# Kernel optimization log

Measured on AMD Instinct MI355X. Metric: run time of the kernel, lower is better.

## Reference

```python
"""Hybrid chunk-causal streaming-encoder trunk: DEPTH layers, each with
(1) an adaLN-modulated parallel-branch temporal mixer (Griffin RG-LRU recurrent
branch + multi-scale causal pooling branch, merged by per-channel sigmoid gates)
and (2) an adaLN-modulated gated MLP with a causal depthwise convolution.
A final RMSNorm closes the trunk.

Inputs:  x (BATCH, SEQ, D_MODEL) float32, c (BATCH, D_MODEL) float32,
         per-layer parameters stacked on a leading DEPTH axis.
Output:  (BATCH, SEQ, D_MODEL)
"""
import jax
import jax.numpy as jnp
from jax import lax

D_MODEL = 2048
BATCH = 2
SEQ = 4096
DEPTH = 2

D_RNN = D_MODEL
LRU_HEADS = 8
LRU_BLOCK = D_RNN // LRU_HEADS
LRU_C = 8.0
CONV_W = 4
D_POOL = D_MODEL // 2
POOL_WINDOWS = (2, 4, 8, 16)
POOL_GROUPS = len(POOL_WINDOWS)
POOL_GW = D_POOL // POOL_GROUPS
N_BRANCH = 2
D_IN = 2 * D_RNN + D_POOL + N_BRANCH * D_MODEL
D_FF = 5632
FFN_CONV_W = 3
N_ADA = 6
EPS = 1e-6


def rms_norm(x, g):
    xf = x.astype(jnp.float32)
    y = xf * lax.rsqrt(jnp.mean(xf * xf, axis=-1, keepdims=True) + EPS)
    return (y * g.astype(jnp.float32)).astype(x.dtype)


def causal_dwconv(x, w, b):
    """Causal depthwise conv over positions. x (B,S,C), w (K,C), b (C,).
    w[K-1] multiplies the current frame, w[0] the frame K-1 steps back."""
    k_w = w.shape[0]
    s = x.shape[1]
    xp = jnp.pad(x, ((0, 0), (k_w - 1, 0), (0, 0)))
    y = b
    for k in range(k_w):
        y = y + xp[:, k:k + s] * w[k]
    return y


def _lru_combine(left, right):
    a1, b1 = left
    a2, b2 = right
    return a1 * a2, a2 * b1 + b2


def rg_lru(x, wa, ba, wx, bx, lam):
    """Real-gated linear recurrent unit. x (B,S,D_RNN)."""
    bsz, s, _ = x.shape
    xh = x.reshape(bsz, s, LRU_HEADS, LRU_BLOCK)
    r = jax.nn.sigmoid((jnp.einsum('bshi,hij->bshj', xh, wa).reshape(bsz, s, D_RNN) + ba).astype(jnp.float32))
    i = jax.nn.sigmoid((jnp.einsum('bshi,hij->bshj', xh, wx).reshape(bsz, s, D_RNN) + bx).astype(jnp.float32))
    log_a = LRU_C * r * jax.nn.log_sigmoid(lam.astype(jnp.float32))
    a = jnp.exp(log_a)
    inp = jnp.sqrt(-jnp.expm1(2.0 * log_a)) * (i * x.astype(jnp.float32))
    _, h = lax.associative_scan(_lru_combine, (a, inp), axis=1)
    return h.astype(x.dtype)


def multiscale_pool(x, w, b, scale):
    """Trailing-window mean (cumulative-sum form) minus identity per channel group,
    then per-group linear map and per-channel scale. x (B,S,D_POOL)."""
    bsz, s, _ = x.shape
    xg = x.reshape(bsz, s, POOL_GROUPS, POOL_GW).astype(jnp.float32)
    pos = jnp.arange(s, dtype=jnp.float32)
    pooled = []
    for g, win in enumerate(POOL_WINDOWS):
        xi = xg[:, :, g]
        cs0 = jnp.pad(jnp.cumsum(xi, axis=1), ((0, 0), (1, 0), (0, 0)))
        upper = cs0[:, 1:]
        lower = jnp.pad(cs0[:, :s + 1 - win], ((0, 0), (win - 1, 0), (0, 0)))
        count = jnp.minimum(pos + 1.0, float(win))[None, :, None]
        pooled.append((upper - lower) / count - xi)
    p = jnp.stack(pooled, axis=2).astype(x.dtype)
    y = jnp.einsum('bsgc,gcd->bsgd', p, w).reshape(bsz, s, D_POOL) + b
    return y * scale


def setup_inputs(seed: int = 0) -> dict:
    key = jax.random.key(seed)
    ks = jax.random.split(key, 32)
    L, D = DEPTH, D_MODEL
    f32 = jnp.float32

    def nrm(k, shape, fan_in, mult=1.0):
        return jax.random.normal(k, shape, f32) * (mult * fan_in ** -0.5)

    def small(k, shape, s=0.02):
        return jax.random.normal(k, shape, f32) * s

    u = jax.random.uniform(ks[10], (L, D_RNN), f32, 0.9, 0.999)
    sig = u ** (1.0 / LRU_C)
    lam = jnp.log(sig) - jnp.log1p(-sig)

    return {
        "x": jax.random.normal(ks[0], (BATCH, SEQ, D), f32),
        "c": jax.random.normal(ks[1], (BATCH, D), f32),
        "ada_w": nrm(ks[2], (L, D, N_ADA * D), D, 0.5),
        "ada_b": small(ks[3], (L, N_ADA * D)),
        "norm_mix_g": 1.0 + small(ks[4], (L, D)),
        "w_in": nrm(ks[5], (L, D, D_IN), D),
        "b_in": small(ks[6], (L, D_IN)),
        "conv_w": nrm(ks[7], (L, CONV_W, D_RNN), CONV_W),
        "conv_b": small(ks[8], (L, D_RNN)),
        "lru_wa": nrm(ks[9], (L, LRU_HEADS, LRU_BLOCK, LRU_BLOCK), LRU_BLOCK),
        "lru_ba": small(ks[11], (L, D_RNN)),
        "lru_wx": nrm(ks[12], (L, LRU_HEADS, LRU_BLOCK, LRU_BLOCK), LRU_BLOCK),
        "lru_bx": small(ks[13], (L, D_RNN)),
        "lru_lambda": lam,
        "pool_w": nrm(ks[14], (L, POOL_GROUPS, POOL_GW, POOL_GW), POOL_GW),
        "pool_b": small(ks[15], (L, D_POOL)),
        "pool_scale": 1.0 + small(ks[16], (L, D_POOL), 0.1),
        "proj_a": nrm(ks[17], (L, D_RNN, D), D_RNN),
        "proj_b": nrm(ks[18], (L, D_POOL, D), D_POOL),
        "w_out": nrm(ks[19], (L, D, D), D),
        "norm_ffn_g": 1.0 + small(ks[20], (L, D)),
        "w_up": nrm(ks[21], (L, D, 2 * D_FF), D),
        "ffn_conv_w": nrm(ks[22], (L, FFN_CONV_W, 2 * D_FF), FFN_CONV_W),
        "ffn_conv_b": small(ks[23], (L, 2 * D_FF)),
        "w_down": nrm(ks[24], (L, D_FF, D), D_FF),
        "final_g": 1.0 + small(ks[25], (D,)),
    }


def reference(x, c, ada_w, ada_b, norm_mix_g, w_in, b_in, conv_w, conv_b,
              lru_wa, lru_ba, lru_wx, lru_bx, lru_lambda, pool_w, pool_b,
              pool_scale, proj_a, proj_b, w_out, norm_ffn_g, w_up, ffn_conv_w,
              ffn_conv_b, w_down, final_g):
    c_act = jax.nn.silu(c)
    for l in range(DEPTH):
        mod = c_act @ ada_w[l] + ada_b[l]
        sh1, sc1, gt1, sh2, sc2, gt2 = [m[:, None, :] for m in jnp.split(mod, N_ADA, axis=-1)]

        h = rms_norm(x, norm_mix_g[l]) * (1.0 + sc1) + sh1
        z = h @ w_in[l] + b_in[l]
        x_rnn, g_rnn, x_pool, g_br = jnp.split(
            z, [D_RNN, 2 * D_RNN, 2 * D_RNN + D_POOL], axis=-1)
        xr = causal_dwconv(x_rnn, conv_w[l], conv_b[l])
        ya = rg_lru(xr, lru_wa[l], lru_ba[l], lru_wx[l], lru_bx[l], lru_lambda[l])
        ya = ya * jax.nn.gelu(g_rnn)
        yb = multiscale_pool(x_pool, pool_w[l], pool_b[l], pool_scale[l])
        gate_a, gate_b = jnp.split(jax.nn.sigmoid(g_br), N_BRANCH, axis=-1)
        merged = gate_a * (ya @ proj_a[l]) + gate_b * (yb @ proj_b[l])
        x = x + gt1 * (merged @ w_out[l])

        h = rms_norm(x, norm_ffn_g[l]) * (1.0 + sc2) + sh2
        up = causal_dwconv(h @ w_up[l], ffn_conv_w[l], ffn_conv_b[l])
        u_act, u_lin = jnp.split(up, 2, axis=-1)
        x = x + gt2 * ((jax.nn.silu(u_act) * u_lin) @ w_down[l])

    return rms_norm(x, final_g)
```

## Files before the change

kernel.hip:

```cpp
#include <hip/hip_runtime.h>
#include <cstdio>
#include <cstdint>

#ifndef PROBE_PH
#define PROBE_PH -1
#endif
#ifndef P1_GEMM_WGS
#define P1_GEMM_WGS 232
#endif
#ifndef P5_GEMM_WGS
#define P5_GEMM_WGS 240
#endif
#ifndef MK_ONE_LAUNCH
#define MK_ONE_LAUNCH 1
#endif

#define GAS __attribute__((address_space(1)))
#define LAS __attribute__((address_space(3)))
typedef unsigned short bf16_t;
typedef short bf16x8 __attribute__((ext_vector_type(8)));
typedef float f32x4 __attribute__((ext_vector_type(4)));
typedef float f32x2 __attribute__((ext_vector_type(2)));
typedef unsigned u32x4 __attribute__((ext_vector_type(4)));
typedef unsigned u32x2 __attribute__((ext_vector_type(2)));
// ... 17 lines not shown
constexpr size_t WS_BIAS2 = WS_BIAS1 + (size_t)NL * NB * DIN * 4;
constexpr size_t WS_SS = WS_BIAS2 + (size_t)NL * NB * DUP * 4;
static_assert(WS_SS + 8 * (size_t)M * 4 <= 2 * MiB, "small region");
constexpr size_t WS_AGG = 2 * MiB;
constexpr size_t WS_FSS = 3 * MiB;
constexpr size_t WS_W = 4 * MiB;
constexpr size_t W_BT1 = 0, W_BTG = 36 * MiB, W_BTP = 38 * MiB, W_BT3 = 39 * MiB, W_BT4 = 51 * MiB, W_BT5 = 59 * MiB, W_BT6 = 103 * MiB, W_LAYER = 125 * MiB;
static_assert((size_t)DIN * DM * 2 == 36 * MiB && (size_t)DUP * DM * 2 == 44 * MiB && (size_t)DM * DFF * 2 == 22 * MiB, "weight sizes");
constexpr size_t WS_X = WS_W + 2 * W_LAYER;
constexpr size_t WS_PB1 = WS_X;
constexpr size_t WS_PB2 = WS_X + 16 * MiB;
static_assert((size_t)NL * NB * 32 * DIN * 4 <= 16 * MiB && (size_t)NL * NB * 32 * DUP * 4 <= 16 * MiB, "partial bias rows");
constexpr size_t WS_XG = WS_X + 64 * MiB;
constexpr size_t WS_XRNN = WS_XG + 32 * MiB;
constexpr size_t WS_GG = WS_XRNN + 32 * MiB;
constexpr size_t WS_XPOOL = WS_GG + 32 * MiB;
constexpr size_t WS_RATIO = WS_XPOOL + 16 * MiB;
constexpr size_t WS_GB = WS_RATIO + 32 * MiB;
constexpr size_t WS_XR = WS_GB + 32 * MiB;
constexpr size_t WS_MERGED = WS_XR;
constexpr size_t WS_PP = WS_XR + 32 * MiB;
constexpr size_t WS_YAB = WS_PP + 16 * MiB;
constexpr size_t WS_AA = WS_YAB + 48 * MiB;
constexpr size_t WS_BB = WS_AA + 64 * MiB;
constexpr size_t WS_ACT = WS_AA;
constexpr size_t WS_UH = WS_ACT + 88 * MiB;
constexpr size_t WS_END = WS_BB + 64 * MiB;
static_assert(WS_UH + (size_t)128 * 4 * DUP * 4 <= WS_END, "ws map");
constexpr int CW_BAR = 4096;
constexpr int CW_CVT = 8192;

__device__ __forceinline__ unsigned cvt_pk_bf16(float lo, float hi) { unsigned r; asm("v_cvt_pk_bf16_f32 %0, %1, %2" : "=v"(r) : "v"(lo), "v"(hi)); return r; }
__device__ __forceinline__ float bf_lo(unsigned w) { return __uint_as_float(w << 16); }
__device__ __forceinline__ float bf_hi(unsigned w) { return __uint_as_float(w & 0xffff0000u); }
__device__ __forceinline__ float bf1(bf16_t h) { return __uint_as_float((unsigned)h << 16); }
__device__ __forceinline__ float fexp2(float x) { return __builtin_amdgcn_exp2f(x); }
__device__ __forceinline__ float frcp(float x) { return __builtin_amdgcn_rcpf(x); }
__device__ __forceinline__ float sigmoid_f(float x) { return frcp(1.f + fexp2(-1.4426950409f * x)); }
__device__ __forceinline__ float gelu_tanh_f(float x) { const float t = x + 0.044715f * x * x * x; return x * frcp(1.f + fexp2(-2.3022082f * t)); }
__device__ __forceinline__ float wave_sum(float v) {
#pragma unroll
    for (int o = 1; o < 64; o <<= 1) v += __shfl_xor(v, o);
    return v;
}
template <int CTRL> __device__ __forceinline__ float dpp0(float x) { return __builtin_bit_cast(float, __builtin_amdgcn_update_dpp(0, __builtin_bit_cast(int, x), CTRL, 0xf, 0xf, true)); }

namespace pg8 {
constexpr int BM = 256, BK = 64, HALF = 128, HTB = HALF * BK * 2, STAGE_BYTES = 8 * HTB, NXCD = 8, WGM = 4;
__host__ __device__ __forceinline__ int lds_byte(int r, int c) { const int st = (r >> 4) * 2 + (c >> 5), rr = r & 15, cc = c & 31, ob = rr * 64 + cc * 2; return st * 1024 + (ob ^ (((ob >> 9) & 1) << 5)); }
__host__ __device__ __forceinline__ void stage_rc(int b, int& R, int& C) { const int st = b / 1024, sb = b % 1024, swz = sb ^ (((sb >> 9) & 1) << 5); R = (st >> 1) * 16 + swz / 64; C = (st & 1) * 32 + (swz % 64) / 2; }
__host__ __device__ __forceinline__ int perm32(int rho) { const int n = rho >> 4, i = rho & 15; return 8 * (i >> 2) + 4 * n + (i & 3); }

struct Unit { int pm, pn; };
struct Gemm { const bf16_t* A; const bf16_t* Bt; int lda, ldb, nt, nM, nN, a_sh, a_mul; };

struct StaticOrder {
    int nM, nN, nwg, G, c;
    __device__ void init(int nM_, int nN_, int G_, int c_) { nM = nM_; nN = nN_; nwg = nM * nN; G = G_; c = c_; }
    __device__ bool next(int i, Unit& u) const {
        const long L = (long)i * G + c; if (L >= nwg) return false;
        int wgid = (int)L; { const int q = nwg / NXCD, r = nwg % NXCD, xcd = wgid % NXCD, off = wgid / NXCD; wgid = (xcd < r ? xcd * (q + 1) : r * (q + 1) + (xcd - r) * q) + off; }
        const int nig = WGM * nN, gid = wgid / nig, fm = gid * WGM, gsz = (nM - fm) < WGM ? (nM - fm) : WGM;
        u.pm = fm + ((wgid % nig) % gsz); u.pn = (wgid % nig) / gsz; return true;
    }
};

template <class Epi, bool ALIGN_EPI, class Sched = StaticOrder>
__device__ __forceinline__ void gemm_phase(LAS unsigned char* lds, const Gemm g, const Sched& S, const Epi& E) {
    int tid = threadIdx.x; asm volatile("" : "+v"(tid)); tid &= 511;
    const int wid = __builtin_amdgcn_readfirstlane(tid >> 6), lane = tid & 63, wr = wid >> 2, wc = wid & 3, fr = lane & 15, fq = lane >> 4;
    const int nt = g.nt;
    unsigned voffA[2], voffB[2];
#pragma unroll
    for (int i = 0; i < 2; ++i) { int R, C; stage_rc(tid * 16 + i * 8192, R, C); const int Rb = Epi::PERM == 2 ? ((R >> 5) * 64 + perm32(R & 31)) : Epi::PERM == 1 ? ((R & ~31) + perm32(R & 31)) : R;
        voffA[i] = (unsigned)(R * g.lda + C) * 2u; voffB[i] = (unsigned)(Rb * g.ldb + C) * 2u; }
    const size_t kstep = (size_t)(BK * 2);
    const size_t hstepA = (size_t)HALF * g.lda * 2, hstepB = (size_t)(Epi::PERM == 2 ? 32 : HALF) * g.ldb * 2;
    const size_t tstepA = 2 * hstepA, tstepB = (size_t)BM * g.ldb * 2;
    const unsigned ldsw = (unsigned)wid * 1024u;
    const int aoff = lds_byte(wr * 64 + fr, fq * 8), boff = lds_byte(wc * 32 + fr, fq * 8);
#define PG8_SA(b, h) (((b) * 2 + (h)) * HTB)
#define PG8_SB(b, h) ((4 + (b) * 2 + (h)) * HTB)
#define PG8_STAGE(bufoff, gbase, voff) do { _Pragma("unroll") for (int _i = 0; _i < 2; ++_i) \
        __builtin_amdgcn_global_load_lds((const unsigned*)((const char*)(gbase) + (voff)[_i]), (LAS unsigned*)(lds + (bufoff) + ldsw + _i * 8192), 16, 0, 0); } while (0)
#define PG8_LDA(dst, b, h) do { _Pragma("unroll") for (int m = 0; m < 4; ++m) _Pragma("unroll") for (int k = 0; k < 2; ++k) dst[m][k] = *(const LAS bf16x8*)(lds + PG8_SA(b, h) + aoff + m * 2048 + k * 1024); } while (0)
#define PG8_LDB(dst, b, h) do { _Pragma("unroll") for (int n = 0; n < 2; ++n) _Pragma("unroll") for (int k = 0; k < 2; ++k) dst[n][k] = *(const LAS bf16x8*)(lds + PG8_SB(b, h) + boff + n * 2048 + k * 1024); } while (0)
#define PG8_MMA(ai, bj, At, Bt) do { __builtin_amdgcn_s_setprio(1); _Pragma("unroll") for (int m = 0; m < 4; ++m) _Pragma("unroll") for (int n = 0; n < 2; ++n) _Pragma("unroll") for (int k = 0; k < 2; ++k) \
        acc[ai][bj][m][n] = __builtin_amdgcn_mfma_f32_16x16x32_bf16(Bt[n][k], At[m][k], acc[ai][bj][m][n], 0, 0, 0); __builtin_amdgcn_s_setprio(0); } while (0)
#define PG8_WAIT_V(n) asm volatile("s_waitcnt vmcnt(" #n ")" ::: "memory")
#define PG8_WAIT_L(n) asm volatile("s_waitcnt lgkmcnt(" #n ")" ::: "memory")
#define PG8_BAR __builtin_amdgcn_s_barrier()
#define PG8_SCHED __builtin_amdgcn_sched_barrier(0)
#define PG8_ABASE(u) ((const char*)g.A + (size_t)(u).pm * tstepA + (size_t)(((u).pn >> g.a_sh) * g.a_mul) * 2)
#define PG8_BBASE(u) ((const char*)g.Bt + (size_t)(u).pn * tstepB)
    Unit cur, nxt; int ui = 0;
    if (!S.next(0, cur)) return;
    f32x4 acc[2][2][4][2];
#pragma unroll
    for (int a = 0; a < 2; ++a)
#pragma unroll
        for (int b = 0; b < 2; ++b)
#pragma unroll
            for (int m = 0; m < 4; ++m)
#pragma unroll
                for (int n = 0; n < 2; ++n) acc[a][b][m][n] = (f32x4){0.f, 0.f, 0.f, 0.f};
    bf16x8 At[4][2], B0[2][2], B1[2][2];
    const char* cA = PG8_ABASE(cur); const char* cB = PG8_BBASE(cur);
    PG8_STAGE(PG8_SB(0, 0), cB, voffB); PG8_STAGE(PG8_SB(0, 1), cB + hstepB, voffB); PG8_STAGE(PG8_SA(0, 0), cA, voffA); PG8_STAGE(PG8_SA(0, 1), cA + hstepA, voffA);
    if (wr == 1) PG8_BAR;
    PG8_WAIT_V(2); PG8_BAR;
    PG8_STAGE(PG8_SB(1, 0), cB + kstep, voffB); PG8_STAGE(PG8_SA(1, 0), cA + kstep, voffA); PG8_STAGE(PG8_SB(1, 1), cB + hstepB + kstep, voffB);
    PG8_WAIT_V(6); PG8_BAR;
    for (;;) {
        const bool has_next = S.next(ui + 1, nxt);
        const char* nA = has_next ? PG8_ABASE(nxt) : cA; const char* nB = has_next ? PG8_BBASE(nxt) : cB;
#pragma unroll 1
        for (int t = 0; t < nt; t += 2) {
            const bool last = (t == nt - 2);
            if constexpr (Epi::MIDK) { if (t == E.midk_t) E.mid(acc, cur, wr, wc, fr, fq); }
            const char* a1 = cA + (size_t)(t + 1) * kstep;
            const char* a2 = last ? nA : cA + (size_t)(t + 2) * kstep; const char* b2 = last ? nB : cB + (size_t)(t + 2) * kstep;
            const char* a3 = a2 + kstep; const char* b3 = b2 + kstep;
            PG8_LDB(B0, 0, 0); PG8_LDB(B1, 0, 1); PG8_SCHED; PG8_LDA(At, 0, 0); PG8_STAGE(PG8_SA(1, 1), a1 + hstepA, voffA);
            PG8_WAIT_V(8); PG8_WAIT_L(0); PG8_BAR; PG8_MMA(0, 0, At, B0); PG8_MMA(0, 1, At, B1); PG8_BAR; PG8_SCHED;
            PG8_LDA(At, 0, 1); PG8_STAGE(PG8_SB(0, 0), b2, voffB); PG8_STAGE(PG8_SB(0, 1), b2 + hstepB, voffB); PG8_STAGE(PG8_SA(0, 0), a2, voffA);
            PG8_WAIT_V(8); PG8_WAIT_L(0); PG8_BAR; PG8_MMA(1, 0, At, B0); PG8_MMA(1, 1, At, B1); PG8_BAR; PG8_SCHED;
            PG8_LDB(B0, 1, 0); PG8_LDB(B1, 1, 1); PG8_SCHED; PG8_LDA(At, 1, 0); PG8_STAGE(PG8_SA(0, 1), a2 + hstepA, voffA);
            PG8_WAIT_V(8); PG8_WAIT_L(0); PG8_BAR; PG8_MMA(0, 0, At, B0); PG8_MMA(0, 1, At, B1); PG8_BAR; PG8_SCHED;
// ... 324 lines not shown
        { int t_ = threadIdx.x; asm volatile("" : "+v"(t_)); fr = t_ & 15; fq = (t_ >> 4) & 3; }
        const int b = u.pm >> 4, col0 = u.pn * BM + wc * 64 + 8 * fq;
        LAS float* P = (LAS float*)lds;
        const bool lo = fr < 8; const int fr7 = fr & 7;
        f32x4 xn[2][2][4][2]; f32x4 gv[2][2], rgv[2][2];
#pragma unroll
        for (int bj = 0; bj < 2; ++bj)
#pragma unroll
            for (int n = 0; n < 2; ++n) { const size_t ci = (size_t)b * DM + col0 + 32 * bj + 4 * n; gv[bj][n] = *(const f32x4*)(gt + ci); const f32x4 gs = *(const f32x4*)(gsrc + ci); rgv[bj][n] = (f32x4){1.0f / gs[0], 1.0f / gs[1], 1.0f / gs[2], 1.0f / gs[3]}; }
#pragma unroll
        for (int ai = 0; ai < 2; ++ai)
#pragma unroll
            for (int m = 0; m < 4; ++m) { const size_t goff = (size_t)(u.pm * BM + ai * HALF + wr * 64 + m * 16) * DM + col0; float q = 0.f;
                u32x4 h0, h1; ld_lines16(xsrc_b + goff, DM, lo, fr7, h0, h1); f32x4 xs[2][2]; unpack8(h0, xs[0][0], xs[0][1]); unpack8(h1, xs[1][0], xs[1][1]);
#pragma unroll
                for (int bj = 0; bj < 2; ++bj) { const f32x4 x0 = xs[bj][0] * rgv[bj][0], x1 = xs[bj][1] * rgv[bj][1];
                    const f32x4 v0 = x0 + gv[bj][0] * acc[ai][bj][m][0], v1 = x1 + gv[bj][1] * acc[ai][bj][m][1]; xn[ai][bj][m][0] = v0; xn[ai][bj][m][1] = v1;
                    q += ((v0[0] * v0[0] + v0[1] * v0[1]) + (v0[2] * v0[2] + v0[3] * v0[3])) + ((v1[0] * v1[0] + v1[1] * v1[1]) + (v1[2] * v1[2] + v1[3] * v1[3]));
                    asm volatile("" : "+v"(xn[ai][bj][m][0]), "+v"(xn[ai][bj][m][1]), "+v"(q) :: "memory"); }
                q += __shfl_xor(q, 16); q += __shfl_xor(q, 32); if (fq == 0) P[(ai * HALF + wr * 64 + m * 16 + fr) * 4 + wc] = q; }
        asm volatile("s_waitcnt lgkmcnt(0)" ::: "memory"); __builtin_amdgcn_s_barrier(); asm volatile("" ::: "memory");
        const int t = wid * 64 + lane;
        if (t < 256) {
            const float s = (P[t * 4 + 0] + P[t * 4 + 1]) + (P[t * 4 + 2] + P[t * 4 + 3]);
            unsigned* w0 = fss + (size_t)u.pm * BM + t;
            __hip_atomic_store(w0 + (size_t)u.pn * M, __float_as_uint(-s), __ATOMIC_RELAXED, __HIP_MEMORY_SCOPE_AGENT);
            unsigned wv[8]; unsigned spins = 0;
            for (;;) { bool ok = true;
#pragma unroll
                for (int j = 0; j < 8; ++j) { wv[j] = __hip_atomic_load(w0 + (size_t)j * M, __ATOMIC_RELAXED, __HIP_MEMORY_SCOPE_AGENT); ok = ok && (wv[j] >> 31); }
                if (__all(ok) || ++spins > (1u << 20)) break;
                __builtin_amdgcn_s_sleep(4); }
            float tot = 0.f;
#pragma unroll
            for (int j = 0; j < 8; ++j) tot += -__uint_as_float(wv[j]);
            P[1024 + t] = __builtin_amdgcn_rsqf(tot * (1.0f / DM) + EPS);
        }
        asm volatile("s_waitcnt lgkmcnt(0)" ::: "memory"); __builtin_amdgcn_s_barrier(); asm volatile("" ::: "memory");
        f32x4 fv[2][2];
#pragma unroll
        for (int bj = 0; bj < 2; ++bj)
#pragma unroll
            for (int n = 0; n < 2; ++n) fv[bj][n] = *(const f32x4*)(fg + col0 + 32 * bj + 4 * n);
#pragma unroll
        for (int ai = 0; ai < 2; ++ai)
#pragma unroll
            for (int m = 0; m < 4; ++m) { const size_t goff = (size_t)(u.pm * BM + ai * HALF + wr * 64 + m * 16) * DM + col0; const float rs = P[1024 + ai * HALF + wr * 64 + m * 16 + fr];
#pragma unroll
                for (int bj = 0; bj < 2; ++bj) st_lines(out + goff + 32 * bj, DM, lo, fr7, xn[ai][bj][m][0] * rs * fv[bj][0], xn[ai][bj][m][1] * rs * fv[bj][1], 4);
                asm volatile("" ::: "memory"); }
    }
};

struct EpiUp {
    static constexpr int PERM = 1; static constexpr bool AFTER_DRAIN = false, MIDK = false;
    const LAS float* tab; const LAS float* btab; const float* cw; const float* cbias; bf16_t* act; float* uh; int midk_t;
    __device__ __forceinline__ void mid(Acc&, const Unit&, int, int, int, int) const {}
    __device__ __forceinline__ void operator()(const Acc& acc, const Unit& u, int ui, int wr, int wc, int fr, int fq) const {
        { int t_ = threadIdx.x; asm volatile("" : "+v"(t_)); fr = t_ & 15; fq = (t_ >> 4) & 3; }
        const int b = u.pm >> 4, lc0 = wc * 32 + 8 * fq;
        const LAS float* rtab = tab + ui * 256 + wr * 64 + fr;
        u32x2 keep[2][4];
#pragma unroll
        for (int n = 0; n < 2; ++n) {
            const int lc = lc0 + 4 * n, ca = u.pn * HALF + lc;
            f32x4 w0[2], w1[2], w2[2], cb[2], bv[2];
#pragma unroll
            for (int bj = 0; bj < 2; ++bj) { const int nc = bj * DFF + ca;
                w0[bj] = *(const f32x4*)(cw + nc); w1[bj] = *(const f32x4*)(cw + DUP + nc); w2[bj] = *(const f32x4*)(cw + 2 * DUP + nc); cb[bj] = *(const f32x4*)(cbias + nc);
                bv[bj] = *(const LAS f32x4*)(btab + ui * 256 + bj * HALF + lc); }
#pragma unroll
            for (int ai = 0; ai < 2; ++ai) {
                const int rbase = u.pm * BM + ai * HALF + wr * 64, sb = rbase >> 6;
                f32x4 pu[2] = {(f32x4){0.f, 0.f, 0.f, 0.f}, (f32x4){0.f, 0.f, 0.f, 0.f}};
#pragma unroll
                for (int m = 0; m < 4; ++m) { const int row = rbase + m * 16 + fr; const float rs = rtab[ai * HALF + m * 16];
                    f32x4 cv[2];
#pragma unroll
                    for (int bj = 0; bj < 2; ++bj) { const f32x4 uu = acc[ai][bj][m][n] * rs + bv[bj];
                        if (m == 0 && fr < 2) *(f32x4*)(uh + ((size_t)sb * 4 + fr) * DUP + u.pn * BM + bj * HALF + lc) = uu;
                        if (m == 3 && fr >= 14) *(f32x4*)(uh + ((size_t)sb * 4 + 2 + (fr - 14)) * DUP + u.pn * BM + bj * HALF + lc) = uu;
                        f32x4 c = cb[bj] + w2[bj] * uu;
#pragma unroll
                        for (int i = 0; i < 4; ++i) { const float u1 = dpp_old<0x111>(dpp0<0x10F>(pu[bj][i]), uu[i]), u2 = dpp_old<0x112>(dpp0<0x10E>(pu[bj][i]), uu[i]);
                            c[i] += w1[bj][i] * u1 + w0[bj][i] * u2; }
                        cv[bj] = c; pu[bj] = uu; }
                    f32x4 o;
#pragma unroll
                    for (int i = 0; i < 4; ++i) o[i] = cv[0][i] * sigmoid_f(cv[0][i]) * cv[1][i];
                    { u32x2 w; w.x = cvt_pk_bf16(o[0], o[1]); w.y = cvt_pk_bf16(o[2], o[3]);
                      if (n == 0) keep[ai][m] = w; else if (!(m == 0 && fr < 2)) { u32x4 w4; w4.x = keep[ai][m].x; w4.y = keep[ai][m].y; w4.z = w.x; w4.w = w.y; *(u32x4*)(act + (size_t)row * DFF + ca - 4) = w4; } }
                    asm volatile("" ::: "memory"); }
            }
        }
    }
};
}

constexpr int PTR_OFF = RING_BYTES + 512;
__device__ __forceinline__ unsigned long long lds_ptr(LAS unsigned char* lds, int i) {
    const volatile LAS unsigned* p = (const volatile LAS unsigned*)(lds + PTR_OFF) + 2 * i;
    const unsigned lo = __builtin_amdgcn_readfirstlane(p[0]), hi = __builtin_amdgcn_readfirstlane(p[1]);
    return ((unsigned long long)hi << 32) | lo;
}

#define XB_TMO      128
#define XB_XCNT(j)  (256  + 64 * (j))
#define XB_XSUB(j)  (1280 + 64 * (j))
#define XB_XGEN(j)  (2304 + 64 * (j))
#define XB_TOP      3328
#define XB_TOPGEN   3392
#define XCD_BAR_WORDS 3456
#define XB_SPIN_CAP (1u << 18)
__device__ __forceinline__ unsigned xb_ld(unsigned* p)              { return __hip_atomic_load(p, __ATOMIC_RELAXED, __HIP_MEMORY_SCOPE_AGENT); }
__device__ __forceinline__ unsigned xb_add(unsigned* p, unsigned v) { return __hip_atomic_fetch_add(p, v, __ATOMIC_RELAXED, __HIP_MEMORY_SCOPE_AGENT); }
__device__ __forceinline__ unsigned xb_xcc_id() { return (unsigned)__builtin_amdgcn_s_getreg((3 << 11) | 20) & 0xFu; }
#define XB_SPIN(cond, bar) do { unsigned _sp = 0; while (cond) { __builtin_amdgcn_s_sleep(1); \
    if ((++_sp & 255u) == 0u) { if (xb_ld(&(bar)[XB_TMO])) break; if (_sp > XB_SPIN_CAP) { atomicAdd(&(bar)[XB_TMO], 1u); break; } } } } while (0)
struct XcdBarrier { unsigned* bar; unsigned x; volatile LAS unsigned* st; };
__device__ __forceinline__ XcdBarrier xcd_barrier_post(unsigned* bar, volatile LAS unsigned* st) {
    XcdBarrier b; b.bar = bar; b.x = xb_xcc_id(); b.st = st;
    if (threadIdx.x == 0) (void)xb_add(&bar[XB_XCNT(b.x)], 1u);
    return b;
}
__device__ __forceinline__ void xcd_barrier_complete(unsigned* bar, unsigned x, unsigned& nloc, unsigned& nx) {
    const unsigned G = gridDim.x * gridDim.y * gridDim.z;
    unsigned sum, cnt, mine, sp = 0u;
    for (;;) {
        sum = 0u; cnt = 0u; mine = 0u;
#pragma unroll
        for (unsigned j = 0; j < 16; ++j) { const unsigned c = xb_ld(&bar[XB_XCNT(j)]); sum += c; cnt += (c > 0u) ? 1u : 0u; mine = (j == x) ? c : mine; }
        if (sum == G) break;
        __builtin_amdgcn_s_sleep(1);
        if ((++sp & 255u) == 0u) { if (xb_ld(&bar[XB_TMO])) break; if (sp > XB_SPIN_CAP) { atomicAdd(&bar[XB_TMO], 1u); break; } }
    }
    nloc = mine > 0u ? mine : 1u; nx = cnt > 0u ? cnt : 1u;
}
__device__ __forceinline__ void xcd_barrier(LAS unsigned char* lds) {
    asm volatile("s_waitcnt vmcnt(0)" ::: "memory");
    __syncthreads();
    if (threadIdx.x == 0) {
        XcdBarrier b; b.bar = (unsigned*)(lds_ptr(lds, 27) + WS_CTL) + CW_BAR; b.x = xb_xcc_id(); b.st = (volatile LAS unsigned*)(lds + MISC_OFF) + 8;
        unsigned* bar = b.bar; unsigned bx_ = b.x;
        asm volatile("" : "+v"(bar), "+s"(bx_));
// ... 144 lines not shown
    p0_convert(a, CVT_A_LO, CVT_A_HI, gw, ngw, lane);
    float* ss = (float*)(a.ws + WS_SS); bf16_t* xg = (bf16_t*)(a.ws + WS_XG);
    for (int row = gw; row < M; row += ngw) { const int b = row / SEQ; const float* xr = a.in[I_X] + (size_t)row * DM; const float* mm = mod + (size_t)b * NADA + DM; float s = 0.f;
#pragma unroll
        for (int j = 0; j < 8; ++j) { const int c = (j * 64 + lane) * 4; const f32x4 xv = __builtin_nontemporal_load((const f32x4*)(xr + c)), gv = *(const f32x4*)(a.in[I_NMG] + c), sc = *(const f32x4*)(mm + c);
            s += (xv[0] * xv[0] + xv[1] * xv[1]) + (xv[2] * xv[2] + xv[3] * xv[3]); const f32x4 y = xv * (gv * (1.f + sc));
            u32x2 w; w.x = cvt_pk_bf16(y[0], y[1]); w.y = cvt_pk_bf16(y[2], y[3]); *(u32x2*)(xg + (size_t)row * DM + c) = w; }
        s = wave_sum(s);
        if (lane < 8) ss[(size_t)lane * M + row] = lane == 0 ? s : 0.f; }
}

__device__ __forceinline__ void build_xr_tile(const Args& a, int l, int pm, int head, int tid) {
    const int strip = tid >> 5, c = head * 256 + (tid & 31) * 8, row0 = pm * 256 + strip * 16, t0 = row0 % SEQ;
    const float* cw = a.in[I_CONVW] + (size_t)l * 4 * DRNN + c; const float* cb = a.in[I_CONVB] + (size_t)l * DRNN + c;
    f32x4 w0[4], w1[4];
#pragma unroll
    for (int k = 0; k < 4; ++k) { w0[k] = *(const f32x4*)(cw + (size_t)k * DRNN); w1[k] = *(const f32x4*)(cw + (size_t)k * DRNN + 4); }
    const f32x4 b0 = *(const f32x4*)cb, b1 = *(const f32x4*)(cb + 4);
    const bf16_t* src = (const bf16_t*)(a.ws + WS_XRNN) + (size_t)row0 * DRNN + c; bf16_t* dst = (bf16_t*)(a.ws + WS_XR) + (size_t)row0 * DRNN + c;
    f32x4 h0[3], h1[3];
#pragma unroll
    for (int d = 0; d < 3; ++d) { h0[d] = (f32x4){0.f, 0.f, 0.f, 0.f}; h1[d] = h0[d]; if (t0 >= 3 - d) { const u32x4 w = *(const u32x4*)(src - (size_t)(3 - d) * DRNN); pg8::unpack8(w, h0[d], h1[d]); } }
#pragma unroll
    for (int j = 0; j < 16; ++j) { const u32x4 w = *(const u32x4*)(src + (size_t)j * DRNN); f32x4 x0, x1; pg8::unpack8(w, x0, x1);
        const f32x4 o0 = b0 + w0[0] * h0[0] + w0[1] * h0[1] + w0[2] * h0[2] + w0[3] * x0, o1 = b1 + w1[0] * h1[0] + w1[1] * h1[1] + w1[2] * h1[2] + w1[3] * x1;
        *(u32x4*)(dst + (size_t)j * DRNN) = pg8::pack8(o0, o1);
        h0[0] = h0[1]; h0[1] = h0[2]; h0[2] = x0; h1[0] = h1[1]; h1[1] = h1[2]; h1[2] = x1; }
}
__device__ __forceinline__ void build_pp_tile(const Args& a, int pm, int g, int tid) {
    const int strip = tid >> 5, c = g * 256 + (tid & 31) * 8, row0 = pm * 256 + strip * 16, t0 = row0 % SEQ, win = 2 << g;
    const bf16_t* src = (const bf16_t*)(a.ws + WS_XPOOL) + (size_t)row0 * DPOOL + c; bf16_t* dst = (bf16_t*)(a.ws + WS_PP) + (size_t)row0 * DPOOL + c;
    f32x4 s0 = (f32x4){0.f, 0.f, 0.f, 0.f}, s1 = s0;
    for (int d = 1; d < win; ++d) if (t0 >= d) { const u32x4 w = *(const u32x4*)(src - (size_t)d * DPOOL); f32x4 y0, y1; pg8::unpack8(w, y0, y1); s0 += y0; s1 += y1; }
#pragma unroll 4
    for (int j = 0; j < 16; ++j) { const int t = t0 + j; const u32x4 w = *(const u32x4*)(src + (size_t)j * DPOOL); f32x4 x0, x1; pg8::unpack8(w, x0, x1); s0 += x0; s1 += x1;
        const float inv = 1.0f / (float)((t + 1 < win) ? t + 1 : win);
        *(u32x4*)(dst + (size_t)j * DPOOL) = pg8::pack8(s0 * inv - x0, s1 * inv - x1);
        if (t - (win - 1) >= 0) { const u32x4 wo = *(const u32x4*)(src + (size_t)(j - (win - 1)) * DPOOL); f32x4 y0, y1; pg8::unpack8(wo, y0, y1); s0 -= y0; s1 -= y1; } }
}

__device__ __forceinline__ void p5_fixup(const Args& a, int l, int gtid, int ngt) {
    const float* uh = (const float*)(a.ws + WS_UH); bf16_t* act = (bf16_t*)(a.ws + WS_ACT);
    const float* cw = a.in[I_FCW] + (size_t)l * 3 * DUP; const float* cb = a.in[I_FCB] + (size_t)l * DUP;
    for (int it = gtid; it < 128 * 2 * DFF; it += ngt) { const int ch = it % DFF, r = (it / DFF) & 1, sb = it / (2 * DFF), row = 64 * sb + r;
        const int j = ch / 128, w = ch % 128; const bool edge = (sb % 64) == 0; float cv[2];
#pragma unroll
        for (int bj = 0; bj < 2; ++bj) { const int tc = 256 * j + 128 * bj + w, nc = bj * DFF + ch;
            const float u0 = uh[((size_t)sb * 4 + r) * DUP + tc];
            float u1, u2;
            if (r == 1) { u1 = uh[((size_t)sb * 4 + 0) * DUP + tc]; u2 = edge ? 0.f : uh[((size_t)(sb - 1) * 4 + 3) * DUP + tc]; }
            else { u1 = edge ? 0.f : uh[((size_t)(sb - 1) * 4 + 3) * DUP + tc]; u2 = edge ? 0.f : uh[((size_t)(sb - 1) * 4 + 2) * DUP + tc]; }
            cv[bj] = cb[nc] + cw[2 * DUP + nc] * u0 + cw[DUP + nc] * u1 + cw[nc] * u2; }
        const float o = cv[0] * sigmoid_f(cv[0]) * cv[1];
        act[(size_t)row * DFF + ch] = (bf16_t)(cvt_pk_bf16(o, 0.f) & 0xffffu); }
}

__device__ __forceinline__ void p_final(const Args& a, int gw, int ngw, int lane) {
    const float* X = (const float*)(a.ws + WS_X); const float* ss = (const float*)(a.ws + WS_SS);
    for (int row = gw; row < M; row += ngw) { const float rs = pg8::row_rstd(ss, row);
#pragma unroll
        for (int j = 0; j < 8; ++j) { const int c = (j * 64 + lane) * 4; *(f32x4*)(a.out + (size_t)row * DM + c) = *(const f32x4*)(X + (size_t)row * DM + c) * rs * *(const f32x4*)(a.in[I_FING] + c); } }
}

constexpr int PH_P0A = 0, PH_P0B = 1, PH_LAYER0 = 2, PH_PER_LAYER = 7, PH_FINAL = -1000, N_PHASES = PH_LAYER0 + NL * PH_PER_LAYER;
__host__ __device__ constexpr int phase_kind(int ph) {
    if (ph == PH_P0A) return 0; if (ph == PH_P0B) return 1; if (ph == PH_FINAL) return 11;
    const int sub = (ph - PH_LAYER0) % PH_PER_LAYER;
    return sub == 0 ? 2 : sub == 1 ? 4 : 4 + sub;
}
template <int KIND, bool DUMMY = false>
__device__ __forceinline__ void run_kind(int ph, LAS unsigned char* lds) {
    int tid = threadIdx.x, bx = blockIdx.x, G = gridDim.x; asm volatile("" : "+v"(tid), "+s"(bx), "+s"(G));
    const int lane = tid & 63, wave = __builtin_amdgcn_readfirstlane(tid >> 6);
    const int vcu = (G % 8 == 0) ? (bx % 8) * (G / 8) + bx / 8 : bx;
    const int gw = vcu * NWAVES + wave, ngw = G * NWAVES, gtid = bx * 512 + tid, ngt = G * 512;
    Args a;
#pragma unroll
    for (int i = 0; i < 26; ++i) a.in[i] = (const float*)lds_ptr(lds, i);
    a.out = (float*)lds_ptr(lds, 26); a.ws = (unsigned char*)lds_ptr(lds, 27); a.ph_lo = ph; a.ph_hi = ph + 1;
    asm volatile("" : "+s"(ph));
    const int l = (ph - PH_LAYER0) / PH_PER_LAYER;
    const bf16_t* wl = (const bf16_t*)(a.ws + WS_W + (size_t)l * W_LAYER);
    const float* ss = (const float*)(a.ws + WS_SS);
    pg8::StaticOrder S;
    if constexpr (KIND == 0) { p0_ada(a, lds, G, tid, bx); }
    else if constexpr (KIND == 1) { p0b(a, gw, ngw, lane, gtid, ngt); }
    else if constexpr (KIND == 11) { p_final(a, gw, ngw, lane); }
    else if constexpr (KIND == 2) {
        const int GGm = (G == 256 && !DUMMY) ? P1_GEMM_WGS : G;
        pg8::Gemm g{(const bf16_t*)(a.ws + WS_XG), wl + W_BT1 / 2, DM, DM, DM / 64, M / 256, DIN / 256, 31, 0}; S.init(g.nM, g.nN, GGm, bx);
        if (bx < GGm) {
        pg8::fill_tabs(lds, S, ss, (const float*)(a.ws + WS_PB1) + (size_t)(l * NB) * 32 * DIN, DIN, tid);
        pg8::EpiZ E{(const LAS float*)(lds + pg8::TAB_OFF), (const LAS float*)(lds + pg8::BTAB_OFF), (bf16_t*)(a.ws + WS_XRNN), (bf16_t*)(a.ws + WS_GG), (bf16_t*)(a.ws + WS_XPOOL), (bf16_t*)(a.ws + WS_RATIO), -1};
        pg8::gemm_phase<pg8::EpiZ, true>(lds, g, S, E);
        }
        if (!DUMMY) p0_convert(a, cvt_b_lo(l), cvt_b_hi(l), gw, ngw, lane, (unsigned*)(a.ws + WS_CTL) + CW_CVT + 512 * (2 * l), bx & 7);
    } else if constexpr (KIND == 4) {
        { pg8::Gemm g{(const bf16_t*)(a.ws + WS_XR), wl + W_BTG / 2, DRNN, 256, 4, M / 256, 16, 1, 256}; pg8::GateOrder GO{bx};
          { pg8::Unit u; for (int i = 0; i < 2 && GO.next(i, u); ++i) build_xr_tile(a, l, u.pm, u.pn >> 1, tid); }
          asm volatile("s_waitcnt vmcnt(0)" ::: "memory"); __syncthreads();
          pg8::EpiGates E{a.in[I_BA] + (size_t)l * DRNN, a.in[I_BX] + (size_t)l * DRNN, (const float*)(a.ws + WS_LRUK) + (size_t)l * DRNN, (const bf16_t*)(a.ws + WS_XR), (const bf16_t*)(a.ws + WS_GG), (bf16_t*)(a.ws + WS_YAB),
                          (unsigned long long*)(a.ws + WS_AGG) + (size_t)l * NB * 16 * DRNN, lds, -1};
          pg8::gemm_phase<pg8::EpiGates, true, pg8::GateOrder>(lds, g, GO, E); }
    } else if constexpr (KIND == 12) {
        { pg8::Gemm g{(const bf16_t*)(a.ws + WS_PP), wl + W_BTP / 2, DPOOL, 256, 4, M / 256, 4, 0, 256}; S.init(g.nM, g.nN, G, bx);
          { pg8::Unit u; for (int i = 0; i < 8 && S.next(i, u); ++i) build_pp_tile(a, u.pm, u.pn, tid); }
          asm volatile("s_waitcnt vmcnt(0)" ::: "memory"); __syncthreads();
          pg8::EpiPool E{a.in[I_POOLB] + (size_t)l * DPOOL, a.in[I_POOLS] + (size_t)l * DPOOL, (bf16_t*)(a.ws + WS_YAB), -1};
          pg8::gemm_phase<pg8::EpiPool, true>(lds, g, S, E); }
    } else if constexpr (KIND == 6) {
        pg8::Gemm g{(const bf16_t*)(a.ws + WS_YAB), wl + W_BT3 / 2, 3072, 3072, 48, M / 256, DM / 256, 31, 0}; S.init(g.nM, g.nN, G, bx);
        pg8::EpiMerge E{(const bf16_t*)(a.ws + WS_RATIO), (bf16_t*)(a.ws + WS_MERGED), 32};
        pg8::gemm_phase<pg8::EpiMerge, false>(lds, g, S, E);
    } else if constexpr (KIND == 7) {
        pg8::Gemm g{(const bf16_t*)(a.ws + WS_MERGED), wl + W_BT4 / 2, DM, DM, DM / 64, M / 256, DM / 256, 31, 0}; S.init(g.nM, g.nN, G, bx);
        const float* gt1 = (const float*)(a.ws + WS_GT1) + (size_t)l * NB * DM; const float* gm2 = (const float*)(a.ws + WS_GM2) + (size_t)l * NB * DM;
        if (l == 0) { pg8::EpiResid<true> E{a.in[I_X], nullptr, nullptr, (bf16_t*)(a.ws + WS_XG), gt1, gm2, (float*)(a.ws + WS_SS), -1}; pg8::gemm_phase<pg8::EpiResid<true>, false>(lds, g, S, E); }
        else { pg8::EpiResid<false> E{nullptr, (const bf16_t*)(a.ws + WS_XG), (const float*)(a.ws + WS_GM1) + (size_t)l * NB * DM, (bf16_t*)(a.ws + WS_XG), gt1, gm2, (float*)(a.ws + WS_SS), -1}; pg8::gemm_phase<pg8::EpiResid<false>, false>(lds, g, S, E); }
    } else if constexpr (KIND == 8) {
        const int GGm = (G == 256 && !DUMMY) ? P5_GEMM_WGS : G;
        pg8::Gemm g{(const bf16_t*)(a.ws + WS_XG), wl + W_BT5 / 2, DM, DM, DM / 64, M / 256, DUP / 256, 31, 0}; S.init(g.nM, g.nN, GGm, bx);
        if (bx < GGm) {
        pg8::fill_tabs(lds, S, ss, (const float*)(a.ws + WS_PB2) + (size_t)(l * NB) * 32 * DUP, DUP, tid);
        pg8::EpiUp E{(const LAS float*)(lds + pg8::TAB_OFF), (const LAS float*)(lds + pg8::BTAB_OFF), a.in[I_FCW] + (size_t)l * 3 * DUP, a.in[I_FCB] + (size_t)l * DUP, (bf16_t*)(a.ws + WS_ACT), (float*)(a.ws + WS_UH), -1};
        pg8::gemm_phase<pg8::EpiUp, true>(lds, g, S, E);
        }
        if (!DUMMY) p0_convert(a, cvt_c_lo(l), cvt_c_hi(l), gw, ngw, lane, (unsigned*)(a.ws + WS_CTL) + CW_CVT + 512 * (2 * l + 1), bx & 7);
    } else if constexpr (KIND == 9) { p5_fixup(a, l, gtid, ngt);
    } else {
        pg8::Gemm g{(const bf16_t*)(a.ws + WS_ACT), wl + W_BT6 / 2, DFF, DFF, DFF / 64, M / 256, DM / 256, 31, 0}; S.init(g.nM, g.nN, G, bx);
        if (l == NL - 1 && !DUMMY) {
            pg8::EpiFinal E{(const bf16_t*)(a.ws + WS_XG), (const float*)(a.ws + WS_GM2) + (size_t)l * NB * DM, a.out, (const float*)(a.ws + WS_GT2) + (size_t)l * NB * DM, a.in[I_FING], (unsigned*)(a.ws + WS_FSS), -1};
            pg8::gemm_phase<pg8::EpiFinal, false>(lds, g, S, E);
        } else {
        pg8::EpiResid<false> E{nullptr, (const bf16_t*)(a.ws + WS_XG), (const float*)(a.ws + WS_GM2) + (size_t)l * NB * DM, (bf16_t*)(a.ws + (DUMMY ? WS_RATIO : WS_XG)), (const float*)(a.ws + WS_GT2) + (size_t)l * NB * DM,
                        (const float*)(a.ws + WS_GM1) + (size_t)(l + 1 < NL ? l + 1 : l) * NB * DM, (float*)(a.ws + (DUMMY ? WS_AGG : WS_SS)), -1};
        pg8::gemm_phase<pg8::EpiResid<false>, false>(lds, g, S, E);
        }
    }
}
#define MK_PROLOGUE \
    extern __shared__ __attribute__((aligned(16))) unsigned char lds_raw[]; \
    LAS unsigned char* lds = (LAS unsigned char*)lds_raw; \
    const int tid = threadIdx.x; \
    volatile LAS unsigned* MISC = (volatile LAS unsigned*)(lds + MISC_OFF); \
    for (int u = tid; u < (LDS_BYTES - RING_BYTES) / 4; u += 512) ((LAS unsigned*)(lds + RING_BYTES))[u] = 0u; \
    __syncthreads(); \
    if (tid == 0) { LAS unsigned long long* pt = (LAS unsigned long long*)(lds + PTR_OFF); \
        _Pragma("unroll") for (int i = 0; i < 26; ++i) pt[i] = (unsigned long long)a.in[i]; \
        pt[26] = (unsigned long long)a.out; pt[27] = (unsigned long long)a.ws; } \
    __syncthreads();

#if MK_ONE_LAUNCH
template <int PH> __device__ __forceinline__ void run_from(LAS unsigned char* lds) {
    if constexpr (PH < N_PHASES) {
        if constexpr (PH == PROBE_PH) { run_kind<phase_kind(PH), true>(PH, lds); if constexpr (phase_kind(PH) == 4) run_kind<12, true>(PH, lds); xcd_barrier(lds); }
        run_kind<phase_kind(PH)>(PH, lds);
        if constexpr (phase_kind(PH) == 4) run_kind<12>(PH, lds);
        if constexpr (PH + 1 < N_PHASES) xcd_barrier(lds);
        run_from<PH + 1>(lds);
    }
}
__global__ void __launch_bounds__(NWAVES * 64, 2) mk_fwd(Args a) {
    MK_PROLOGUE
    (void)xcd_barrier_post((unsigned*)(a.ws + WS_CTL) + CW_BAR, MISC + 8);
    run_from<0>(lds);
}
#else
template <int KIND>
__global__ void __launch_bounds__(NWAVES * 64, 2) mk_phase(Args a) {
    MK_PROLOGUE
    (void)MISC;
    run_kind<KIND>(a.ph_lo, lds);
}
#endif

#if !MK_ONE_LAUNCH
template <int KIND> static void launch_kind(int grid, hipStream_t stream, const Args& a) {
    static bool attr = false;
    if (!attr) { (void)hipFuncSetAttribute((const void*)mk_phase<KIND>, hipFuncAttributeMaxDynamicSharedMemorySize, LDS_BYTES); attr = true; }
    hipLaunchKernelGGL(mk_phase<KIND>, dim3(grid), dim3(NWAVES * 64), LDS_BYTES, stream, a);
}
#endif
// ... 32 lines not shown
```

Baseline: 2.233 ms.

## Swizzle FFN activation layout and use DPP fmac for causal conv taps

The up-projection epilogue now writes the gated activation in a swizzled row/column layout, so each lane stores a contiguous 16-byte chunk. The fixup path writes the same swizzled layout. The down-projection GEMM gets an a_swz flag that undoes the swizzle when staging A tiles. The causal depthwise conv taps are rewritten as inline-asm v_fmac_f32_dpp with row shifts, replacing separate DPP moves plus FMAs. This adds layout coupling across three phases and hand-written asm whose DPP hazard handling must be correct.

```diff
diff --git a/kernel.hip b/kernel.hip
--- a/kernel.hip
+++ b/kernel.hip
@@ -93,7 +93,7 @@
 __host__ __device__ __forceinline__ int perm32(int rho) { const int n = rho >> 4, i = rho & 15; return 8 * (i >> 2) + 4 * n + (i & 3); }
 
 struct Unit { int pm, pn; };
-struct Gemm { const bf16_t* A; const bf16_t* Bt; int lda, ldb, nt, nM, nN, a_sh, a_mul; };
+struct Gemm { const bf16_t* A; const bf16_t* Bt; int lda, ldb, nt, nM, nN, a_sh, a_mul, a_swz = 0; };
 
 struct StaticOrder {
     int nM, nN, nwg, G, c;
@@ -114,7 +114,8 @@
     unsigned voffA[2], voffB[2];
 #pragma unroll
     for (int i = 0; i < 2; ++i) { int R, C; stage_rc(tid * 16 + i * 8192, R, C); const int Rb = Epi::PERM == 2 ? ((R >> 5) * 64 + perm32(R & 31)) : Epi::PERM == 1 ? ((R & ~31) + perm32(R & 31)) : R;
-        voffA[i] = (unsigned)(R * g.lda + C) * 2u; voffB[i] = (unsigned)(Rb * g.ldb + C) * 2u; }
+        const int Ra = g.a_swz ? ((R & ~8) | (((C >> 5) & 1) << 3)) : R, Ca = g.a_swz ? ((C & ~32) | (((R >> 3) & 1) << 5)) : C;
+        voffA[i] = (unsigned)(Ra * g.lda + Ca) * 2u; voffB[i] = (unsigned)(Rb * g.ldb + C) * 2u; }
     const size_t kstep = (size_t)(BK * 2);
     const size_t hstepA = (size_t)HALF * g.lda * 2, hstepB = (size_t)(Epi::PERM == 2 ? 32 : HALF) * g.ldb * 2;
     const size_t tstepA = 2 * hstepA, tstepB = (size_t)BM * g.ldb * 2;
@@ -545,6 +546,34 @@
     }
 };
 
+template <bool PREV> __device__ __forceinline__ f32x4 conv_taps(const f32x4 c, const f32x4 uu, const f32x4 pu, const f32x4 w1, const f32x4 w0) {
+    float c0 = c[0], c1 = c[1], c2 = c[2], c3 = c[3];
+    asm("s_nop 1\n\t"
+        "v_fmac_f32_dpp %0, %4, %8 row_shr:1 row_mask:0xf bank_mask:0xf\n\t"
+        "v_fmac_f32_dpp %1, %5, %9 row_shr:1 row_mask:0xf bank_mask:0xf\n\t"
+        "v_fmac_f32_dpp %2, %6, %10 row_shr:1 row_mask:0xf bank_mask:0xf\n\t"
+        "v_fmac_f32_dpp %3, %7, %11 row_shr:1 row_mask:0xf bank_mask:0xf\n\t"
+        "v_fmac_f32_dpp %0, %4, %12 row_shr:2 row_mask:0xf bank_mask:0xf\n\t"
+        "v_fmac_f32_dpp %1, %5, %13 row_shr:2 row_mask:0xf bank_mask:0xf\n\t"
+        "v_fmac_f32_dpp %2, %6, %14 row_shr:2 row_mask:0xf bank_mask:0xf\n\t"
+        "v_fmac_f32_dpp %3, %7, %15 row_shr:2 row_mask:0xf bank_mask:0xf"
+        : "+v"(c0), "+v"(c1), "+v"(c2), "+v"(c3)
+        : "v"(uu[0]), "v"(uu[1]), "v"(uu[2]), "v"(uu[3]), "v"(w1[0]), "v"(w1[1]), "v"(w1[2]), "v"(w1[3]), "v"(w0[0]), "v"(w0[1]), "v"(w0[2]), "v"(w0[3]));
+    if constexpr (PREV) {
+        asm("s_nop 1\n\t"
+            "v_fmac_f32_dpp %0, %4, %8 row_shl:15 row_mask:0xf bank_mask:0xf\n\t"
+            "v_fmac_f32_dpp %1, %5, %9 row_shl:15 row_mask:0xf bank_mask:0xf\n\t"
+            "v_fmac_f32_dpp %2, %6, %10 row_shl:15 row_mask:0xf bank_mask:0xf\n\t"
+            "v_fmac_f32_dpp %3, %7, %11 row_shl:15 row_mask:0xf bank_mask:0xf\n\t"
+            "v_fmac_f32_dpp %0, %4, %12 row_shl:14 row_mask:0xf bank_mask:0xf\n\t"
+            "v_fmac_f32_dpp %1, %5, %13 row_shl:14 row_mask:0xf bank_mask:0xf\n\t"
+            "v_fmac_f32_dpp %2, %6, %14 row_shl:14 row_mask:0xf bank_mask:0xf\n\t"
+            "v_fmac_f32_dpp %3, %7, %15 row_shl:14 row_mask:0xf bank_mask:0xf"
+            : "+v"(c0), "+v"(c1), "+v"(c2), "+v"(c3)
+            : "v"(pu[0]), "v"(pu[1]), "v"(pu[2]), "v"(pu[3]), "v"(w1[0]), "v"(w1[1]), "v"(w1[2]), "v"(w1[3]), "v"(w0[0]), "v"(w0[1]), "v"(w0[2]), "v"(w0[3]));
+    }
+    return (f32x4){c0, c1, c2, c3};
+}
 struct EpiUp {
     static constexpr int PERM = 1; static constexpr bool AFTER_DRAIN = false, MIDK = false;
     const LAS float* tab; const LAS float* btab; const float* cw; const float* cbias; bf16_t* act; float* uh; int midk_t;
@@ -573,16 +602,13 @@
                     for (int bj = 0; bj < 2; ++bj) { const f32x4 uu = acc[ai][bj][m][n] * rs + bv[bj];
                         if (m == 0 && fr < 2) *(f32x4*)(uh + ((size_t)sb * 4 + fr) * DUP + u.pn * BM + bj * HALF + lc) = uu;
                         if (m == 3 && fr >= 14) *(f32x4*)(uh + ((size_t)sb * 4 + 2 + (fr - 14)) * DUP + u.pn * BM + bj * HALF + lc) = uu;
-                        f32x4 c = cb[bj] + w2[bj] * uu;
-#pragma unroll
-                        for (int i = 0; i < 4; ++i) { const float u1 = dpp_old<0x111>(dpp0<0x10F>(pu[bj][i]), uu[i]), u2 = dpp_old<0x112>(dpp0<0x10E>(pu[bj][i]), uu[i]);
-                            c[i] += w1[bj][i] * u1 + w0[bj][i] * u2; }
-                        cv[bj] = c; pu[bj] = uu; }
+                        const f32x4 c = cb[bj] + w2[bj] * uu;
+                        cv[bj] = m == 0 ? conv_taps<false>(c, uu, uu, w1[bj], w0[bj]) : conv_taps<true>(c, uu, pu[bj], w1[bj], w0[bj]); pu[bj] = uu; }
                     f32x4 o;
 #pragma unroll
                     for (int i = 0; i < 4; ++i) o[i] = cv[0][i] * sigmoid_f(cv[0][i]) * cv[1][i];
                     { u32x2 w; w.x = cvt_pk_bf16(o[0], o[1]); w.y = cvt_pk_bf16(o[2], o[3]);
-                      if (n == 0) keep[ai][m] = w; else if (!(m == 0 && fr < 2)) { u32x4 w4; w4.x = keep[ai][m].x; w4.y = keep[ai][m].y; w4.z = w.x; w4.w = w.y; *(u32x4*)(act + (size_t)row * DFF + ca - 4) = w4; } }
+                      if (n == 0) keep[ai][m] = w; else if (!(m == 0 && fr < 2)) { u32x4 w4; w4.x = keep[ai][m].x; w4.y = keep[ai][m].y; w4.z = w.x; w4.w = w.y; *(u32x4*)(act + (size_t)(rbase + m * 16 + (fr & 7) + 8 * (wc & 1)) * DFF + u.pn * HALF + 64 * (wc >> 1) + 32 * (fr >> 3) + 8 * fq) = w4; } }
                     asm volatile("" ::: "memory"); }
             }
         }
@@ -833,7 +859,7 @@
             else { u1 = edge ? 0.f : uh[((size_t)(sb - 1) * 4 + 3) * DUP + tc]; u2 = edge ? 0.f : uh[((size_t)(sb - 1) * 4 + 2) * DUP + tc]; }
             cv[bj] = cb[nc] + cw[2 * DUP + nc] * u0 + cw[DUP + nc] * u1 + cw[nc] * u2; }
         const float o = cv[0] * sigmoid_f(cv[0]) * cv[1];
-        act[(size_t)row * DFF + ch] = (bf16_t)(cvt_pk_bf16(o, 0.f) & 0xffffu); }
+        act[(size_t)(row + 8 * ((ch >> 5) & 1)) * DFF + (ch & ~32)] = (bf16_t)(cvt_pk_bf16(o, 0.f) & 0xffffu); }
 }
 
 __device__ __forceinline__ void p_final(const Args& a, int gw, int ngw, int lane) {
@@ -909,7 +935,7 @@
         if (!DUMMY) p0_convert(a, cvt_c_lo(l), cvt_c_hi(l), gw, ngw, lane, (unsigned*)(a.ws + WS_CTL) + CW_CVT + 512 * (2 * l + 1), bx & 7);
     } else if constexpr (KIND == 9) { p5_fixup(a, l, gtid, ngt);
     } else {
-        pg8::Gemm g{(const bf16_t*)(a.ws + WS_ACT), wl + W_BT6 / 2, DFF, DFF, DFF / 64, M / 256, DM / 256, 31, 0}; S.init(g.nM, g.nN, G, bx);
+        pg8::Gemm g{(const bf16_t*)(a.ws + WS_ACT), wl + W_BT6 / 2, DFF, DFF, DFF / 64, M / 256, DM / 256, 31, 0, 1}; S.init(g.nM, g.nN, G, bx);
         if (l == NL - 1 && !DUMMY) {
             pg8::EpiFinal E{(const bf16_t*)(a.ws + WS_XG), (const float*)(a.ws + WS_GM2) + (size_t)l * NB * DM, a.out, (const float*)(a.ws + WS_GT2) + (size_t)l * NB * DM, a.in[I_FING], (unsigned*)(a.ws + WS_FSS), -1};
             pg8::gemm_phase<pg8::EpiFinal, false>(lds, g, S, E);
```

Result: no change. 2.204 ms (-1.3%).
